# Performance work log

Measured on AMD Instinct MI355X. Metric: run time of the kernel, lower is better.

Reference implementation:

```python
import math
import jax, jax.numpy as jnp
from jax import lax

D_MODEL = 2048
BATCH = 4
SEQ = 2048
DEPTH = 4
DEC_BATCH = 128
DEC_SEQ = 1

N_AB = (DEPTH + 1) // 2
N_C = DEPTH // 2
D_A = D_MODEL // 2
GS_A = 16
G_A = D_A // GS_A
N_A = 64
D_B = D_MODEL // 2
K_B = 128
H_B = D_B // K_B
V_B = D_B // H_B
D_IN_AB = D_A + 4 * D_B
CHUNK_B = 64
D_RNN = (D_MODEL * 4 // 3) // 256 * 256
NB_C = 16
BS_C = D_RNN // NB_C
CONV_W = 4
LRU_C = 8.0
D_FF = (D_MODEL * 8 // 3) // 128 * 128
N_MOD = 9
EPS = 1e-6


def rmsnorm(x, w):
    xf = x.astype(jnp.float32)
    y = xf * lax.rsqrt(jnp.mean(xf * xf, axis=-1, keepdims=True) + EPS)
    return (y * w.astype(jnp.float32)).astype(x.dtype)


def modulate(h, shift, scale):
    return h * (1.0 + scale) + shift


def swiglu(h, w_gu, w_d):
    gate, up = jnp.split(h @ w_gu, 2, axis=-1)
    return (jax.nn.silu(gate) * up) @ w_d


def cmul(ar, ai, br, bi):
    return ar * br - ai * bi, ar * bi + ai * br


def complex_linear_scan(ar, ai, br, bi):
    def combine(e1, e2):
        a1r, a1i, b1r, b1i = e1
        a2r, a2i, b2r, b2i = e2
        nar, nai = cmul(a2r, a2i, a1r, a1i)
        tr, ti = cmul(a2r, a2i, b1r, b1i)
        return nar, nai, tr + b2r, ti + b2i
    return lax.associative_scan(combine, (ar, ai, br, bi), axis=1)


def real_linear_scan(a, b):
    def combine(e1, e2):
        a1, b1 = e1
        a2, b2 = e2
        return a1 * a2, a2 * b1 + b2
    return lax.associative_scan(combine, (a, b), axis=1)[1]


def s5_mixer(u, h0_re, h0_im, lam_re, lam_im, b_re, b_im, c_re, c_im, d_skip, log_step, w_glu, b_glu):
    f32 = jnp.float32
    Bsz, L, _ = u.shape
    uf = u.astype(f32).reshape(Bsz, L, G_A, GS_A)
    step = jnp.exp(log_step.astype(f32))[:, None]
    lr, li = lam_re.astype(f32), lam_im.astype(f32)
    mag = jnp.exp(lr * step)
    abar_r, abar_i = mag * jnp.cos(li * step), mag * jnp.sin(li * step)
    den = lr * lr + li * li
    pr, pim = abar_r - 1.0, abar_i
    zr = (pr * lr + pim * li) / den
    zi = (pim * lr - pr * li) / den
    bbr, bbi = cmul(zr[..., None], zi[..., None], b_re.astype(f32), b_im.astype(f32))
    xr = jnp.einsum("blgk,gnk->blgn", uf, bbr)
    xi = jnp.einsum("blgk,gnk->blgn", uf, bbi)
    ir, ii = cmul(abar_r, abar_i, h0_re.astype(f32), h0_im.astype(f32))
    xr = xr.at[:, 0].add(ir)
    xi = xi.at[:, 0].add(ii)
    ar = jnp.broadcast_to(abar_r, xr.shape)
    ai = jnp.broadcast_to(abar_i, xr.shape)
    _, _, hr, hi = complex_linear_scan(ar, ai, xr, xi)
    y = (jnp.einsum("blgn,gkn->blgk", hr, c_re.astype(f32))
         - jnp.einsum("blgn,gkn->blgk", hi, c_im.astype(f32)))
    y = y.reshape(Bsz, L, D_A) + d_skip.astype(f32) * u.astype(f32)
    y = jax.nn.gelu(y).astype(u.dtype)
    out = y * jax.nn.sigmoid(y @ w_glu + b_glu)
    return out, hr[:, -1].astype(h0_re.dtype), hi[:, -1].astype(h0_im.dtype)


def hgrn2_mixer(q, fz, iv, g, s0, lb, gnorm_w):
    f32 = jnp.float32
    Bsz, L, _ = q.shape
    lbf = lb.astype(f32)
    log_f = jnp.logaddexp(jnp.log(lbf), jnp.log1p(-lbf) + jax.nn.log_sigmoid(fz.astype(f32)))
    k = -jnp.expm1(log_f)
    C = min(CHUNK_B, L)
    n_chunks = -(-L // C)
    pad = n_chunks * C - L

    def to_chunks(t):
        t = jnp.pad(t.astype(f32), ((0, 0), (0, pad), (0, 0)))
        return t.reshape(Bsz, n_chunks, C, H_B, -1).transpose(1, 0, 3, 2, 4)

    qc, kc, vc, gc = to_chunks(q), to_chunks(k), to_chunks(iv), to_chunks(log_f)
    causal = jnp.tril(jnp.ones((C, C), dtype=bool))[:, :, None]

    def chunk_step(S, inp):
        qb, kb, vb, lfb = inp
        G = jnp.cumsum(lfb, axis=2)
        diff = G[:, :, :, None, :] - G[:, :, None, :, :]
        decay = jnp.exp(jnp.where(causal, diff, -jnp.inf))
        scores = jnp.einsum("bhtk,bhsk,bhtsk->bhts", qb, kb, decay)
        o = (jnp.einsum("bhts,bhsv->bhtv", scores, vb)
             + jnp.einsum("bhtk,bhkv->bhtv", qb * jnp.exp(G), S))
        G_last = G[:, :, -1:, :]
        S_new = (jnp.exp(G_last[:, :, 0, :, None]) * S
                 + jnp.einsum("bhsk,bhsv->bhkv", kb * jnp.exp(G_last - G), vb))
        return S_new, o

    S_fin, o = lax.scan(chunk_step, s0.astype(f32), (qc, kc, vc, gc))
    o = o.transpose(1, 0, 3, 2, 4).reshape(Bsz, n_chunks * C, H_B, V_B)[:, :L]
    o = o * lax.rsqrt(jnp.mean(o * o, axis=-1, keepdims=True) + EPS) * gnorm_w.astype(f32)
    o = o * jax.nn.silu(g.astype(f32).reshape(Bsz, L, H_B, V_B))
    return o.reshape(Bsz, L, D_B).astype(q.dtype), S_fin.astype(s0.dtype)


def block_diag(x, w, b):
    xb = x.reshape(x.shape[0], x.shape[1], NB_C, BS_C)
    return jnp.einsum("blnj,njk->blnk", xb, w).reshape(x.shape) + b


def rglru_block(h, conv_buf, h0, w_in_c, conv_w, conv_b, w_ga, b_ga, w_gx, b_gx, lru_lambda, w_out_c):
    f32 = jnp.float32
    gate_br, xr = jnp.split(h @ w_in_c, 2, axis=-1)
    L = xr.shape[1]
    xp = jnp.concatenate([conv_buf.astype(xr.dtype), xr], axis=1)
    xc = conv_b + xp[:, 0:L] * conv_w[0]
    for j in range(1, CONV_W):
        xc = xc + xp[:, j:j + L] * conv_w[j]
    new_buf = xp[:, L:]
    r = jax.nn.sigmoid(block_diag(xc, w_ga, b_ga).astype(f32))
    ig = jax.nn.sigmoid(block_diag(xc, w_gx, b_gx).astype(f32))
    log_a = LRU_C * r * jax.nn.log_sigmoid(lru_lambda.astype(f32))
    a = jnp.exp(log_a)
    bterm = jnp.sqrt(-jnp.expm1(2.0 * log_a)) * ig * xc.astype(f32)
    bterm = bterm.at[:, 0].add(a[:, 0] * h0.astype(f32))
    hs = real_linear_scan(a, bterm)
    y = (jax.nn.gelu(gate_br.astype(f32)) * hs).astype(h.dtype) @ w_out_c
    return y, new_buf.astype(conv_buf.dtype), hs[:, -1].astype(h0.dtype)


def run_group(x, c, s5_re0, s5_im0, hgrn0, lru0, conv0, P):
    Bsz = x.shape[0]
    lb_all = jnp.cumsum(jax.nn.softmax(P["hg_lb_logits"].astype(jnp.float32), axis=0), axis=0)
    lb_all = lb_all - lb_all[0:1]
    sc = jax.nn.silu(c)
    s5r_l, s5i_l, hg_l, lru_l, conv_l = [], [], [], [], []
    for l in range(DEPTH):
        j = l // 2
        m = (sc @ P["w_ada"][l] + P["b_ada"][l]).reshape(Bsz, N_MOD, 1, D_MODEL)
        h = modulate(rmsnorm(x, P["norm_w"][l, 0]), m[:, 0], m[:, 1])
        x = x + 0.5 * m[:, 2] * swiglu(h, P["w_ffn_gu"][l, 0], P["w_ffn_d"][l, 0])
        h = modulate(rmsnorm(x, P["norm_w"][l, 1]), m[:, 3], m[:, 4])
        if l % 2 == 0:
            z = h @ P["w_in_ab"][j]
            u, q, fz, iv, g = jnp.split(z, [D_A, D_A + D_B, D_A + 2 * D_B, D_A + 3 * D_B], axis=-1)
            ya, s5r, s5i = s5_mixer(u, s5_re0[j], s5_im0[j], P["s5_lam_re"][j], P["s5_lam_im"][j],
                                    P["s5_b_re"][j], P["s5_b_im"][j], P["s5_c_re"][j], P["s5_c_im"][j],
                                    P["s5_d"][j], P["s5_log_step"][j], P["s5_w_glu"][j], P["s5_b_glu"][j])
            yb, hgS = hgrn2_mixer(q, fz, iv, g, hgrn0[j], lb_all[j], P["hg_norm_w"][j])
            mix = jnp.concatenate([ya, yb], axis=-1) @ P["w_out_ab"][j]
            s5r_l.append(s5r)
            s5i_l.append(s5i)
            hg_l.append(hgS)
        else:
            mix, cb, hl = rglru_block(h, conv0[j], lru0[j], P["w_in_c"][j], P["conv_w"][j], P["conv_b"][j],
                                      P["w_gate_a"][j], P["b_gate_a"][j], P["w_gate_x"][j], P["b_gate_x"][j],
                                      P["lru_lambda"][j], P["w_out_c"][j])
            conv_l.append(cb)
            lru_l.append(hl)
        x = x + m[:, 5] * mix
        h = modulate(rmsnorm(x, P["norm_w"][l, 2]), m[:, 6], m[:, 7])
        x = x + 0.5 * m[:, 8] * swiglu(h, P["w_ffn_gu"][l, 1], P["w_ffn_d"][l, 1])
    y = rmsnorm(x, P["final_norm_w"])
    return y, jnp.stack(s5r_l), jnp.stack(s5i_l), jnp.stack(hg_l), jnp.stack(lru_l), jnp.stack(conv_l)


def setup_inputs(seed: int = 0) -> dict:
    key = jax.random.key(seed)
    ks = iter(jax.random.split(key, 64))
    f32 = jnp.float32

    def nrm(shape, scale):
        return jax.random.normal(next(ks), shape, f32) * scale

    n_idx = jnp.arange(N_A, dtype=f32)
    a0 = jax.random.uniform(next(ks), (N_C, D_RNN), f32, 0.9, 0.999)
    p = a0 ** (1.0 / LRU_C)
    return {
        "x_prompt": nrm((BATCH, SEQ, D_MODEL), 1.0),
        "x_sample": nrm((DEC_BATCH, DEC_SEQ, D_MODEL), 1.0),
        "state_s5_re": nrm((N_AB, DEC_BATCH, G_A, N_A), 0.1),
        "state_s5_im": nrm((N_AB, DEC_BATCH, G_A, N_A), 0.1),
        "state_hgrn": nrm((N_AB, DEC_BATCH, H_B, K_B, V_B), 0.5),
        "state_lru": nrm((N_C, DEC_BATCH, D_RNN), 0.5),
        "state_conv": nrm((N_C, DEC_BATCH, CONV_W - 1, D_RNN), 1.0),
        "c_prompt": nrm((BATCH, D_MODEL), 1.0),
        "c_sample": nrm((DEC_BATCH, D_MODEL), 1.0),
        "norm_w": 1.0 + nrm((DEPTH, 3, D_MODEL), 0.02),
        "final_norm_w": 1.0 + nrm((D_MODEL,), 0.02),
        "w_ada": nrm((DEPTH, D_MODEL, N_MOD * D_MODEL), 0.5 * D_MODEL ** -0.5),
        "b_ada": nrm((DEPTH, N_MOD * D_MODEL), 0.02),
        "w_ffn_gu": nrm((DEPTH, 2, D_MODEL, 2 * D_FF), D_MODEL ** -0.5),
        "w_ffn_d": nrm((DEPTH, 2, D_FF, D_MODEL), D_FF ** -0.5),
        "w_in_ab": nrm((N_AB, D_MODEL, D_IN_AB), D_MODEL ** -0.5),
        "s5_lam_re": -0.5 * (1.0 + nrm((N_AB, G_A, N_A), 0.01)),
        "s5_lam_im": math.pi * n_idx + nrm((N_AB, G_A, N_A), 0.01),
        "s5_b_re": nrm((N_AB, G_A, N_A, GS_A), (2 * GS_A) ** -0.5),
        "s5_b_im": nrm((N_AB, G_A, N_A, GS_A), (2 * GS_A) ** -0.5),
        "s5_c_re": nrm((N_AB, G_A, GS_A, N_A), N_A ** -0.5),
        "s5_c_im": nrm((N_AB, G_A, GS_A, N_A), N_A ** -0.5),
        "s5_d": nrm((N_AB, D_A), 0.5),
        "s5_log_step": jax.random.uniform(next(ks), (N_AB, G_A), f32, math.log(1e-3), math.log(1e-1)),
        "s5_w_glu": nrm((N_AB, D_A, D_A), D_A ** -0.5),
        "s5_b_glu": nrm((N_AB, D_A), 0.02),
        "hg_lb_logits": nrm((N_AB, D_B), 0.1),
        "hg_norm_w": 1.0 + nrm((N_AB, V_B), 0.02),
        "w_out_ab": nrm((N_AB, D_A + D_B, D_MODEL), (D_A + D_B) ** -0.5),
# ... rest of the reference not shown
```

## Files before the change

kernel.hip:

```cpp
#include <hip/hip_runtime.h>
#include <cstdio>
#include <cstdint>

namespace pg8 {
#define PG8_LAS __attribute__((address_space(3)))
typedef unsigned short bf16_t;
typedef short bf16x8 __attribute__((ext_vector_type(8)));
typedef float f32x4 __attribute__((ext_vector_type(4)));
typedef unsigned u32x4 __attribute__((ext_vector_type(4)));
constexpr int BM = 256, BK = 64, HALF = 128, HTB = HALF * BK * 2  , STAGE_BYTES = 8 * HTB, NXCD = 8, WGM = 8;

__host__ __device__ __forceinline__ int lds_byte(int r, int c) { const int st = (r >> 4) * 2 + (c >> 5), rr = r & 15, cc = c & 31, ob = rr * 64 + cc * 2; return st * 1024 + (ob ^ (((ob >> 9) & 1) << 5)); }
__host__ __device__ __forceinline__ void stage_rc(int b, int& R, int& C) { const int st = b / 1024, sb = b % 1024, swz = sb ^ (((sb >> 9) & 1) << 5); R = (st >> 1) * 16 + swz / 64; C = (st & 1) * 32 + (swz % 64) / 2; }
__host__ __device__ __forceinline__ int perm32(int rho) { const int n = rho >> 4, i = rho & 15; return 8 * (i >> 2) + 4 * n + (i & 3); }

struct Unit { int pm, pn, ks; };
struct Gemm { const bf16_t* A; const bf16_t* Bt; int lda, ldb, K; };

struct StaticOrder {
    int nM, nN, nwg, G, c;
    __host__ __device__ void init(int nM_, int nN_, int G_, int c_) { nM = nM_; nN = nN_; nwg = nM * nN; G = G_; c = c_; }
    __host__ __device__ bool next(int i, Unit& u) const {
        const long L = (long)i * G + c; if (L >= nwg) return false;
        int wgid = (int)L; { const int q = nwg / NXCD, r = nwg % NXCD, xcd = wgid % NXCD, off = wgid / NXCD; wgid = (xcd < r ? xcd * (q + 1) : r * (q + 1) + (xcd - r) * q) + off; }
// ... 362 lines not shown
        for (int ai = 0; ai < 2; ++ai) { f32x4 xv[4][2][2];
#pragma unroll
            for (int m = 0; m < 4; ++m)
#pragma unroll
                for (int bj = 0; bj < 2; ++bj)
#pragma unroll
                    for (int n = 0; n < 2; ++n) xv[m][bj][n] = *(const f32x4*)(xb + (size_t)(ai * 128 + m * 16) * D + bj * 128 + n * 16);
#pragma unroll
            for (int m = 0; m < 4; ++m)
#pragma unroll
                for (int bj = 0; bj < 2; ++bj)
#pragma unroll
                    for (int n = 0; n < 2; ++n) *(f32x4*)(xb + (size_t)(ai * 128 + m * 16) * D + bj * 128 + n * 16) = xv[m][bj][n] + g[bj][n] * acc[ai][bj][m][n];
            asm volatile("" ::: "memory"); }
    }
};
struct EpiResPart {
    static constexpr bool PERM = false, AFTER_DRAIN = false;
    float* P; const float* mod; float scale;
    __device__ __forceinline__ void operator()(const f32x4 (&acc)[2][2][4][2], const Unit& u, int wr, int wc, int fr, int fq) const {
        const int row0 = u.pm * 256 + wr * 64 + fr, col0 = u.pn * 256 + wc * 32 + 4 * fq;
#pragma unroll
        for (int m = 0; m < 4; ++m) { const int row = row0 + m * 16;
            if (row < TT) { float* pp = P + ((size_t)u.ks * 128 + (row - TP)) * D + col0; const float* mp = mod + (size_t)mrow_of(row) * MODLD + col0;
#pragma unroll
                for (int bj = 0; bj < 2; ++bj)
#pragma unroll
                    for (int n = 0; n < 2; ++n) { const f32x4 g = *(const f32x4*)(mp + bj * 128 + n * 16); *(f32x4*)(pp + bj * 128 + n * 16) = (g * scale) * acc[0][bj][m][n]; } }
            asm volatile("" ::: "memory"); }
    }
};
struct EpiInC {
    static constexpr bool PERM = true, AFTER_DRAIN = false;
    bf16* GB; float* XR;
    __device__ __forceinline__ void operator()(const f32x4 (&acc)[2][2][4][2], const Unit& u, int wr, int wc, int fr, int fq) const {
        const int row0 = u.pm * 256 + wr * 64 + fr;
        if (u.pn < 10) { const int col0 = u.pn * 256 + wc * 32 + 8 * fq;
#pragma unroll
            for (int ai = 0; ai < 2; ++ai)
#pragma unroll
                for (int m = 0; m < 4; ++m) { bf16* rowp = GB + (size_t)(row0 + ai * 128 + m * 16) * DRNN + col0;
#pragma unroll
                    for (int bj = 0; bj < 2; ++bj) { const f32x4 v0 = acc[ai][bj][m][0], v1 = acc[ai][bj][m][1];
                        u32x4 w; w.x = cvt_pk_bf16(fgelu(v0[0]), fgelu(v0[1])); w.y = cvt_pk_bf16(fgelu(v0[2]), fgelu(v0[3])); w.z = cvt_pk_bf16(fgelu(v1[0]), fgelu(v1[1])); w.w = cvt_pk_bf16(fgelu(v1[2]), fgelu(v1[3]));
                        *(u32x4*)(rowp + bj * 128) = w; } }
        } else { const int col0 = (u.pn - 10) * 256 + wc * 32 + 8 * fq;
#pragma unroll
            for (int ai = 0; ai < 2; ++ai)
#pragma unroll
                for (int m = 0; m < 4; ++m) { float* rowp = XR + (size_t)(row0 + ai * 128 + m * 16) * DRNN + col0;
#pragma unroll
                    for (int bj = 0; bj < 2; ++bj) { *(f32x4*)(rowp + bj * 128) = acc[ai][bj][m][0]; *(f32x4*)(rowp + bj * 128 + 4) = acc[ai][bj][m][1]; } }
        }
    }
};
struct EpiGlu {
    static constexpr bool PERM = true, AFTER_DRAIN = false;
    bf16* O; const bf16* YA; const float* bias;
    __device__ __forceinline__ void operator()(const f32x4 (&acc)[2][2][4][2], const Unit& u, int wr, int wc, int fr, int fq) const {
        const int row0 = u.pm * 256 + wr * 64 + fr, col0 = u.pn * 256 + wc * 32 + 8 * fq;
        f32x4 bv[2][2];
#pragma unroll
        for (int bj = 0; bj < 2; ++bj)
#pragma unroll
            for (int n = 0; n < 2; ++n) bv[bj][n] = *(const f32x4*)(bias + col0 + bj * 128 + 4 * n);
#pragma unroll
        for (int ai = 0; ai < 2; ++ai)
#pragma unroll
            for (int m = 0; m < 4; ++m) { const size_t row = (size_t)(row0 + ai * 128 + m * 16);
#pragma unroll
                for (int bj = 0; bj < 2; ++bj) { const u32x4 yv = *(const u32x4*)(YA + row * DA + col0 + bj * 128);
                    const f32x4 v0 = acc[ai][bj][m][0] + bv[bj][0], v1 = acc[ai][bj][m][1] + bv[bj][1];
                    u32x4 w; w.x = cvt_pk_bf16(bflo(yv.x) * fsigmoid(v0[0]), bfhi(yv.x) * fsigmoid(v0[1])); w.y = cvt_pk_bf16(bflo(yv.y) * fsigmoid(v0[2]), bfhi(yv.y) * fsigmoid(v0[3]));
                    w.z = cvt_pk_bf16(bflo(yv.z) * fsigmoid(v1[0]), bfhi(yv.z) * fsigmoid(v1[1])); w.w = cvt_pk_bf16(bflo(yv.w) * fsigmoid(v1[2]), bfhi(yv.w) * fsigmoid(v1[3]));
                    *(u32x4*)(O + row * D + col0 + bj * 128) = w; }
                asm volatile("" ::: "memory"); }
    }
};
__device__ __forceinline__ float em1_neg(float x) { float p = fmaf(x, 1.0f / 720.0f, 1.0f / 120.0f); p = fmaf(p, x, 1.0f / 24.0f); p = fmaf(p, x, 1.0f / 6.0f); p = fmaf(p, x, 0.5f); p = fmaf(p, x, 1.0f); p *= x;
    return x > -0.25f ? p : __expf(x) - 1.0f; }
struct EpiGate {
    static constexpr bool PERM = false, AFTER_DRAIN = false;
    unsigned* AB; const float* XC; const float* bga; const float* bgx; const float* ll;
    __device__ __forceinline__ void operator()(const f32x4 (&acc)[2][2][4][2], const Unit& u, int wr, int wc, int fr, int fq) const {
        const int row0 = u.pm * 256 + wr * 64 + fr, ch0 = u.pn * 128 + wc * 32 + 4 * fq;
#pragma unroll
        for (int n = 0; n < 2; ++n) { const f32x4 ba = *(const f32x4*)(bga + ch0 + 16 * n), bx = *(const f32x4*)(bgx + ch0 + 16 * n), lv = *(const f32x4*)(ll + ch0 + 16 * n);
#pragma unroll
            for (int ai = 0; ai < 2; ++ai)
#pragma unroll
                for (int m = 0; m < 4; ++m) { const int row = row0 + ai * 128 + m * 16;
                    if (row < TT) { const size_t off = (size_t)row * DRNN + ch0 + 16 * n; const f32x4 xc = *(const f32x4*)(XC + off); u32x4 o;
#pragma unroll
                        for (int i = 0; i < 4; ++i) { const float r = fsigmoid(acc[ai][0][m][n][i] + ba[i]), ig = fsigmoid(acc[ai][1][m][n][i] + bx[i]);
                            const float la = r * lv[i]; o[i] = cvt_pk_bf16(la, sqrtf(fmaxf(-em1_neg(2.0f * la), 0.0f)) * ig * xc[i]); }
                        *(u32x4*)(AB + off) = o; }
                    asm volatile("" ::: "memory"); } }
    }
};


struct Args { const float* in[N_IN]; float* out; unsigned char* ws; int lo, hi; };
typedef const __attribute__((address_space(4))) unsigned long long* kargp_t;
__device__ __forceinline__ kargp_t kargs() { kargp_t p = (kargp_t)__builtin_amdgcn_kernarg_segment_ptr(); asm volatile("" : "+s"(p)); return p; }
#define INP(i) ((const float*)kargs()[(i)])
#define OUTP ((float*)kargs()[N_IN])
#define WSP ((unsigned char*)kargs()[N_IN + 1])
struct Frame { LAS unsigned char* lds; int tid, lane, wave, vcu, G, gw, NGW, gt, NT, bx; };

__device__ __forceinline__ void tr_item(const float* W, int ldw, int k0, int n0, bf16* WT, int ldk, int drow0, int lane) {
    const int n4 = (lane & 15) * 4, kg = lane >> 4; f32x4 v[2][8];
#pragma unroll
    for (int kh = 0; kh < 2; ++kh) { const float* src = W + (size_t)(k0 + kh * 32 + kg * 8) * ldw + n0 + n4;
#pragma unroll
        for (int i = 0; i < 8; ++i) v[kh][i] = __builtin_nontemporal_load((const f32x4*)(src + (size_t)i * ldw)); }
#pragma unroll
    for (int kh = 0; kh < 2; ++kh)
#pragma unroll
        for (int e = 0; e < 4; ++e) { u32x4 o; o.x = cvt_pk_bf16(v[kh][0][e], v[kh][1][e]); o.y = cvt_pk_bf16(v[kh][2][e], v[kh][3][e]); o.z = cvt_pk_bf16(v[kh][4][e], v[kh][5][e]); o.w = cvt_pk_bf16(v[kh][6][e], v[kh][7][e]);
            *(u32x4*)(WT + (size_t)(drow0 + n4 + e) * ldk + k0 + kh * 32 + kg * 8) = o; }
}
constexpr int IT_GU = 32 * 168, IT_D = 84 * 32, IT_INAB = 32 * 80, IT_GLU = 16 * 16, IT_OUTAB = 32 * 32, IT_INC = 32 * 80, IT_OUTC = 40 * 32;
constexpr int NITEMS_CONV = 8 * IT_GU + 8 * IT_D + 2 * IT_INAB + 2 * IT_GLU + 2 * IT_OUTAB + 2 * IT_INC + 2 * IT_OUTC;

__device__ __forceinline__ void conv_item(int it, int lane) {
// ... 12 lines not shown
        tr_item(INP(I_WGLU) + (size_t)idx * 1024 * 1024, 1024, 64 * kb, 64 * nb, (bf16*)(ws + WS_WGLU) + (size_t)idx * 1024 * 1024, 1024, 64 * nb, lane); return; }
    r -= 2 * IT_GLU;
    if (r < 2 * IT_OUTAB) { const int idx = r / IT_OUTAB; r -= idx * IT_OUTAB; const int kb = r / 32, nb = r % 32;
        tr_item(INP(I_WOUTAB) + (size_t)idx * 2048 * 2048, 2048, 64 * kb, 64 * nb, (bf16*)(ws + WS_WOUTAB) + (size_t)idx * 2048 * 2048, 2048, 64 * nb, lane); return; }
    r -= 2 * IT_OUTAB;
    if (r < 2 * IT_INC) { const int idx = r / IT_INC; r -= idx * IT_INC; const int kb = r / 80, nb = r % 80;
        tr_item(INP(I_WINC) + (size_t)idx * 2048 * 5120, 5120, 64 * kb, 64 * nb, (bf16*)(ws + WS_WINC) + (size_t)idx * 5120 * 2048, 2048, 64 * nb, lane); return; }
    r -= 2 * IT_INC;
    { const int idx = r / IT_OUTC; r -= idx * IT_OUTC; const int kb = r / 32, nb = r % 32;
      tr_item(INP(I_WOUTC) + (size_t)idx * 2560 * 2048, 2048, 64 * kb, 64 * nb, (bf16*)(ws + WS_WOUTC) + (size_t)idx * 2048 * 2560, 2560, 64 * nb, lane); }
}

constexpr int IT_LAYER = 2 * IT_GU + 2 * IT_D + IT_INAB + IT_GLU + IT_OUTAB;
static_assert(IT_LAYER == 2 * IT_GU + 2 * IT_D + IT_INC + IT_OUTC && 4 * IT_LAYER == NITEMS_CONV, "per-layer conversion item counts");
__device__ __forceinline__ void conv_ordered(int oi, int lane) {
    const int l = oi / IT_LAYER, j = l >> 1; int r = oi - l * IT_LAYER; int kind_base;
    const int B_D = 8 * IT_GU, B_INAB = B_D + 8 * IT_D, B_GLU = B_INAB + 2 * IT_INAB, B_OUTAB = B_GLU + 2 * IT_GLU, B_INC = B_OUTAB + 2 * IT_OUTAB, B_OUTC = B_INC + 2 * IT_INC;
    if (r < IT_GU) kind_base = (2 * l) * IT_GU;
    else if ((r -= IT_GU) < IT_D) kind_base = B_D + (2 * l) * IT_D;
    else { r -= IT_D;
        if ((l & 1) == 0) {
            if (r < IT_INAB) kind_base = B_INAB + j * IT_INAB;
            else if ((r -= IT_INAB) < IT_GLU) kind_base = B_GLU + j * IT_GLU;
            else if ((r -= IT_GLU) < IT_OUTAB) kind_base = B_OUTAB + j * IT_OUTAB;
            else { r -= IT_OUTAB; if (r < IT_GU) kind_base = (2 * l + 1) * IT_GU; else { r -= IT_GU; kind_base = B_D + (2 * l + 1) * IT_D; } }
        } else {
            if (r < IT_INC) kind_base = B_INC + j * IT_INC;
            else if ((r -= IT_INC) < IT_OUTC) kind_base = B_OUTC + j * IT_OUTC;
            else { r -= IT_OUTC; if (r < IT_GU) kind_base = (2 * l + 1) * IT_GU; else { r -= IT_GU; kind_base = B_D + (2 * l + 1) * IT_D; } }
        }
    }
    conv_item(kind_base + r, lane);
}
constexpr int CONV_IPW = 4;
constexpr int SLOT_GU = (256 - 106) * 8 * CONV_IPW, SLOT_IN = (256 - 148) * 8 * CONV_IPW;
constexpr int SLOT_LAYER = 2 * SLOT_GU + SLOT_IN;
constexpr int CONV_PRO = 4 * IT_LAYER - 3 * SLOT_LAYER > IT_LAYER ? 4 * IT_LAYER - 3 * SLOT_LAYER : IT_LAYER;
static_assert(CONV_PRO >= IT_LAYER && CONV_PRO + SLOT_LAYER >= 2 * IT_LAYER && CONV_PRO + 2 * SLOT_LAYER >= 3 * IT_LAYER && CONV_PRO + 3 * SLOT_LAYER >= 4 * IT_LAYER, "every layer's weights are converted before the layer starts");
__device__ __forceinline__ void conv_slot(const Frame& F, int l, int slot, int first_idle) {
    if (l >= 3 || F.bx < first_idle) return;
    const int start = CONV_PRO + l * SLOT_LAYER + (slot == 0 ? 0 : slot == 1 ? SLOT_GU : SLOT_GU + SLOT_IN), n = (slot == 1 ? SLOT_IN : SLOT_GU), nw = (256 - first_idle) * 8, w = (F.bx - first_idle) * 8 + F.wave;
    for (int q = 0; q < CONV_IPW; ++q) { const int it = start + q * nw + w; if (q * nw + w < n && it < NITEMS_CONV) conv_ordered(it, F.lane); }
}

__device__ __forceinline__ void phase_ada(const Frame& F, int item0, int istride) {
    unsigned char* ws = WSP; const bf16* SC = (const bf16*)(ws + WS_SC); float* MOD = (float*)(ws + WS_MOD);
    const int r = F.lane & 15, kq = F.lane >> 4;
    for (int item = item0; item < 1152; item += istride) { const int l = item / 288, n0 = (item % 288) * 64;
        const float* W = INP(I_WADA) + (size_t)l * 2048 * NMODW + (size_t)(kq * 8) * NMODW + n0 + 4 * r; const bf16* sp = SC + (size_t)r * D + kq * 8;
        f32x4 acc[9][4];
#pragma unroll
        for (int bt = 0; bt < 9; ++bt)
#pragma unroll
            for (int e = 0; e < 4; ++e) acc[bt][e] = (f32x4){0.f, 0.f, 0.f, 0.f};
#pragma unroll 2
        for (int ks = 0; ks < 64; ++ks) { f32x4 w[8];
#pragma unroll
            for (int i = 0; i < 8; ++i) w[i] = __builtin_nontemporal_load((const f32x4*)(W + (size_t)(ks * 32 + i) * NMODW));
            pg8::bf16x8 wb[4];
#pragma unroll
            for (int e = 0; e < 4; ++e) { u32x4 o; o.x = cvt_pk_bf16(w[0][e], w[1][e]); o.y = cvt_pk_bf16(w[2][e], w[3][e]); o.z = cvt_pk_bf16(w[4][e], w[5][e]); o.w = cvt_pk_bf16(w[6][e], w[7][e]); wb[e] = __builtin_bit_cast(pg8::bf16x8, o); }
#pragma unroll
            for (int bt = 0; bt < 9; ++bt) { const pg8::bf16x8 sa = *(const pg8::bf16x8*)(sp + (size_t)(bt * 16) * D + ks * 32);
#pragma unroll
                for (int e = 0; e < 4; ++e) acc[bt][e] = __builtin_amdgcn_mfma_f32_16x16x32_bf16(wb[e], sa, acc[bt][e], 0, 0, 0); }
        }
        const float* bias = INP(I_BADA) + (size_t)l * NMODW + n0 + 16 * kq; f32x4 bv[4];
// ... 301 lines not shown
        for (int vt = 0; vt < 8; ++vt) { const int cv = h * 128 + vt * 16 + 4 * kq; const u32x2 gv = *(const u32x2*)(Z + (size_t)row * DIN + 4096 + cv); const f32x4 gw = *(const f32x4*)(INP(I_HGNW) + j * 128 + vt * 16 + 4 * kq);
            u32x2 y; y.x = cvt_pk_bf16(o[vt][0] * rs * gw[0] * fsilu(bflo(gv.x)), o[vt][1] * rs * gw[1] * fsilu(bfhi(gv.x))); y.y = cvt_pk_bf16(o[vt][2] * rs * gw[2] * fsilu(bflo(gv.y)), o[vt][3] * rs * gw[3] * fsilu(bfhi(gv.y)));
            *(u32x2*)(MIX + (size_t)row * D + 1024 + cv) = y; }
    }
}
__device__ __forceinline__ void hgrn_sample(const Frame& F, int j) {
    const bf16* Z = (const bf16*)(WSP + WS_Z); bf16* MIX = (bf16*)(WSP + WS_MIX); const float* LB = (const float*)(WSP + WS_LB) + j * 1024;
    LAS float* fb = (LAS float*)F.lds; LAS float* kb = fb + 128; LAS float* qb = kb + 128; LAS float* vb = qb + 128; LAS float* gb = vb + 128; LAS float* red = gb + 128; LAS float* POL = red + 128;
    const int tid = F.tid, v4 = (tid & 31) * 4, kq = tid >> 5;
    for (int item = F.vcu; item < 1024; item += F.G) { const int b = item >> 3, h = item & 7, row = TP + b;
        __syncthreads();
        if (tid < 128) { const bf16* zr = Z + (size_t)row * DIN + h * 128 + tid; const float lb = LB[h * 128 + tid];
            const float q = __uint_as_float((unsigned)zr[1024] << 16), fz = __uint_as_float((unsigned)zr[2048] << 16), iv = __uint_as_float((unsigned)zr[3072] << 16), g = __uint_as_float((unsigned)zr[4096] << 16);
            const float s = fsigmoid(fz); fb[tid] = lb + (1.0f - lb) * s; kb[tid] = (1.0f - lb) * (1.0f - s); qb[tid] = q; vb[tid] = iv; gb[tid] = g; }
        __syncthreads();
        const f32x4 vv = *(const LAS f32x4*)(vb + v4); f32x4 po = (f32x4){0.f, 0.f, 0.f, 0.f};
        const size_t sbase = (size_t)((j * 128 + b) * 8 + h) * 128 * 128;
#pragma unroll
        for (int i = 0; i < 8; ++i) { const int k = kq + 16 * i; const f32x4 s0 = *(const f32x4*)(INP(I_HG) + sbase + (size_t)k * 128 + v4);
            const f32x4 s1 = s0 * fb[k] + vv * kb[k]; *(f32x4*)(OUTP + O_SHG + sbase + (size_t)k * 128 + v4) = s1; po += s1 * qb[k]; }
        *(LAS f32x4*)(POL + kq * 128 + v4) = po;
        __syncthreads();
        float o = 0.f;
        if (tid < 128) {
#pragma unroll
            for (int i = 0; i < 16; ++i) o += POL[i * 128 + tid];
            const float ss = wave_sum(o * o); if (F.lane == 0) red[F.wave] = ss; }
        __syncthreads();
        if (tid < 128) { const float rs = 1.0f / sqrtf((red[0] + red[1]) * (1.0f / 128.0f) + EPS); const float y = o * rs * INP(I_HGNW)[j * 128 + tid] * fsilu(gb[tid]);
            MIX[(size_t)row * D + 1024 + h * 128 + tid] = (bf16)(cvt_pk_bf16(y, 0.f) & 0xffffu); }
    }
    __syncthreads();
}
__device__ __forceinline__ void lru_conv(const Frame& F, int j) {
    const float* XR = (const float*)(WSP + WS_XR); float* XC = (float*)(WSP + WS_XC); bf16* XCB = (bf16*)(WSP + WS_XCB);
    const float* cw = INP(I_CONVW) + (size_t)j * 4 * DRNN; const float* cb = INP(I_CONVB) + (size_t)j * DRNN;
    for (int i = F.gt; i < TT * 640; i += F.NT) { const int row = i / 640, c4 = (i % 640) * 4;
        const f32x4 w0 = *(const f32x4*)(cw + c4), w1 = *(const f32x4*)(cw + DRNN + c4), w2 = *(const f32x4*)(cw + 2 * DRNN + c4), w3 = *(const f32x4*)(cw + 3 * DRNN + c4);
        const f32x4 x3 = *(const f32x4*)(XR + (size_t)row * DRNN + c4); f32x4 x0, x1, x2; const f32x4 zero = (f32x4){0.f, 0.f, 0.f, 0.f};
        if (row < TP) { const int t = row & 2047, b = row >> 11;
            x2 = t >= 1 ? *(const f32x4*)(XR + (size_t)(row - 1) * DRNN + c4) : zero; x1 = t >= 2 ? *(const f32x4*)(XR + (size_t)(row - 2) * DRNN + c4) : zero; x0 = t >= 3 ? *(const f32x4*)(XR + (size_t)(row - 3) * DRNN + c4) : zero;
            if (t >= 2045) *(f32x4*)(OUTP + O_PCONV + (size_t)((j * 4 + b) * 3 + (t - 2045)) * DRNN + c4) = x3;
        } else { const int b = row - TP; const float* cbuf = INP(I_CONV) + (size_t)(j * 128 + b) * 3 * DRNN + c4;
            x0 = *(const f32x4*)cbuf; x1 = *(const f32x4*)(cbuf + DRNN); x2 = *(const f32x4*)(cbuf + 2 * DRNN);
            float* ob = OUTP + O_SCONV + (size_t)(j * 128 + b) * 3 * DRNN + c4; *(f32x4*)ob = x1; *(f32x4*)(ob + DRNN) = x2; *(f32x4*)(ob + 2 * DRNN) = x3; }
        const f32x4 xc = *(const f32x4*)(cb + c4) + x0 * w0 + x1 * w1 + x2 * w2 + x3 * w3;
        *(f32x4*)(XC + (size_t)row * DRNN + c4) = xc; u32x2 w; w.x = cvt_pk_bf16(xc[0], xc[1]); w.y = cvt_pk_bf16(xc[2], xc[3]); *(u32x2*)(XCB + (size_t)row * DRNN + c4) = w; }
}
__device__ __forceinline__ void lru_scan1(const Frame& F) {
    const unsigned* AB = (const unsigned*)(WSP + WS_AA); float* P = (float*)(WSP + WS_LRUP);
    for (int i = F.gt; i < 4 * 16 * 1280; i += F.NT) { const int cp = i % 1280, bc = i / 1280; const size_t base = (size_t)(bc * 128) * DRNN + 2 * cp;
        f32x2 L = (f32x2){0.f, 0.f}, Bv = (f32x2){0.f, 0.f};
#pragma unroll 8
        for (int t = 0; t < 128; ++t) { const u32x2 w = *(const u32x2*)(AB + base + (size_t)t * DRNN); const f32x2 la = (f32x2){bflo(w.x), bflo(w.y)}, bv = (f32x2){bfhi(w.x), bfhi(w.y)};
            L += la; Bv = (f32x2){__expf(la[0]), __expf(la[1])} * Bv + bv; }
        *(f32x4*)(P + (size_t)i * 4) = (f32x4){__expf(L[0]), __expf(L[1]), Bv[0], Bv[1]}; }
}
__device__ __forceinline__ void lru_scan2(const Frame& F, int j) {
    const unsigned* AB = (const unsigned*)(WSP + WS_AA); const float* P = (const float*)(WSP + WS_LRUP);
    const bf16* GB = (const bf16*)(WSP + WS_Z); bf16* MIX = (bf16*)(WSP + WS_MIX);
    for (int i = F.gt; i < 4 * 16 * 1280; i += F.NT) { const int cp = i % 1280, bc = i / 1280, c = bc & 15, b = bc >> 4; const size_t base = (size_t)(bc * 128) * DRNN + 2 * cp;
        f32x2 h = (f32x2){0.f, 0.f};
        for (int cc = 0; cc < c; ++cc) { const f32x4 pv = *(const f32x4*)(P + (size_t)((b * 16 + cc) * 1280 + cp) * 4); h = (f32x2){pv[0], pv[1]} * h + (f32x2){pv[2], pv[3]}; }
#pragma unroll 8
        for (int t = 0; t < 128; ++t) { const size_t o = base + (size_t)t * DRNN; const u32x2 w = *(const u32x2*)(AB + o); const unsigned gw = *(const unsigned*)(GB + o);
            h = (f32x2){__expf(bflo(w.x)), __expf(bflo(w.y))} * h + (f32x2){bfhi(w.x), bfhi(w.y)}; *(unsigned*)(MIX + o) = cvt_pk_bf16(bflo(gw) * h[0], bfhi(gw) * h[1]); }
        if (c == 15) *(f32x2*)(OUTP + O_PLRU + (size_t)(j * 4 + b) * DRNN + 2 * cp) = h; }
    for (int i = F.gt; i < TS * 1280; i += F.NT) { const int cp = i % 1280, b = i / 1280; const size_t o = (size_t)(TP + b) * DRNN + 2 * cp;
        const u32x2 w = *(const u32x2*)(AB + o); const f32x2 h0 = *(const f32x2*)(INP(I_LRU) + (size_t)(j * 128 + b) * DRNN + 2 * cp); const unsigned gw = *(const unsigned*)(GB + o);
        const f32x2 h = (f32x2){__expf(bflo(w.x)), __expf(bflo(w.y))} * h0 + (f32x2){bfhi(w.x), bfhi(w.y)}; *(f32x2*)(OUTP + O_SLRU + (size_t)(j * 128 + b) * DRNN + 2 * cp) = h; *(unsigned*)(MIX + o) = cvt_pk_bf16(bflo(gw) * h[0], bfhi(gw) * h[1]); }
}

#define GEMM_CALL(EpiT, OrdT, E, Aptr, Bptr, LDA, LDB, KK, NM, NN) do { pg8::Gemm g_{(const pg8::bf16_t*)(Aptr), (const pg8::bf16_t*)(Bptr), (LDA), (LDB), (KK)}; OrdT S_; S_.init((NM), (NN), F.G, F.bx); \
    pg8::gemm_phase<EpiT, OrdT, false, true>(F.lds, g_, S_, (E), F.tid); } while (0)
#define GEMM_RES(MODP, SCALE, Aptr, Bptr, LDK, NSPL) do { { EpiRes E{(float*)(ws + WS_X), (MODP), (SCALE)}; GEMM_CALL(EpiRes, pg8::StaticOrder, E, Aptr, Bptr, LDK, LDK, LDK, 32, 8); } \
    { EpiResPart E2{(float*)(ws + WS_PART), (MODP), (SCALE)}; pg8::Gemm g_{(const pg8::bf16_t*)(Aptr), (const pg8::bf16_t*)(Bptr), (LDK), (LDK), (LDK) / (NSPL)}; pg8::SplitKOrder S_; S_.init(32, 8, (NSPL), (LDK) / (NSPL), F.G, F.bx); \
      pg8::gemm_phase<EpiResPart, pg8::SplitKOrder, true, true>(F.lds, g_, S_, E2, F.tid); } } while (0)
__device__ __forceinline__ Frame make_frame(LAS unsigned char* lds, int wid) {
    Frame F; F.lds = lds; int ln = (int)__builtin_amdgcn_mbcnt_hi(~0u, __builtin_amdgcn_mbcnt_lo(~0u, 0u)); asm volatile("" : "+v"(ln)); int bx = blockIdx.x; asm volatile("" : "+s"(bx));
    F.lane = ln; F.wave = wid; F.tid = wid * 64 + ln; F.G = gridDim.x; F.bx = bx;
    F.vcu = (F.G % 8 == 0) ? (bx % 8) * (F.G / 8) + bx / 8 : bx;
    F.gw = F.vcu * NWAVES + F.wave; F.NGW = F.G * NWAVES; F.gt = F.vcu * NTHR + F.tid; F.NT = F.G * NTHR; return F;
}
__global__ void __launch_bounds__(NTHR, 2) fwd_kernel(Args a_unused) {
    extern __shared__ __attribute__((aligned(16))) unsigned char lds_raw[];
    LAS unsigned char* const lds = (LAS unsigned char*)lds_raw;
    volatile LAS unsigned* MISC = (volatile LAS unsigned*)(lds + MISC_OFF);
    for (int u = threadIdx.x; u < (LDS_BYTES - 131072) / 4; u += NTHR) ((LAS unsigned*)(lds + 131072))[u] = 0u;
    __syncthreads();
    int wid0 = __builtin_amdgcn_readfirstlane((int)threadIdx.x >> 6); asm volatile("" : "+s"(wid0)); const int wid = wid0;
    XcdBarrier bar = xcd_barrier_post((unsigned*)(WSP + WS_CTL) + CW_BAR, MISC + 8, wid);
    const int lo = (int)(unsigned)kargs()[N_IN + 2], hi = (int)(unsigned)(kargs()[N_IN + 2] >> 32); int ph = 0;
#define PH_BEGIN if (ph >= lo && ph < hi) { const Frame F = make_frame(lds, wid); unsigned char* const ws = WSP;
#define PH_END } if (ph >= lo && ph + 1 < hi) xcd_barrier(bar); ++ph;

    PH_BEGIN phase_prologue(F); PH_END
    PH_BEGIN phase_ada_conv(F); PH_END

    for (int l = 0; l < 4; ++l) {
        const int j = l >> 1;
#define MODL ((const float*)(ws + WS_MOD) + (size_t)l * NMODW)
        for (int s = 0; s < 2; ++s) {
            if (s == 1) {
                PH_BEGIN phase_norm(F, l, 1, 7); PH_END
                if ((l & 1) == 0) {
                    PH_BEGIN { EpiBf16 E{(bf16*)(ws + WS_Z), DIN}; GEMM_CALL(EpiBf16, pg8::StaticOrder, E, ws + WS_H, ws + WS_WINAB + (size_t)j * 5120 * 2048 * 2, 2048, 2048, 2048, NPAN, 20); conv_slot(F, l, 1, 148); } PH_END
                    PH_BEGIN s5_sample(F, j); __syncthreads(); hgrn_h1(F, j); hgrn_sample(F, j); PH_END
                    PH_BEGIN hgrn_h2(F, j); s5_fused(F, j); PH_END
                    PH_BEGIN hgrn_h3(F, j); PH_END
                    PH_BEGIN { EpiGlu E{(bf16*)(ws + WS_MIX), (const bf16*)(ws + WS_YA), INP(I_BGLU) + j * 1024}; GEMM_CALL(EpiGlu, pg8::StaticOrder, E, ws + WS_YA, ws + WS_WGLU + (size_t)j * 1024 * 1024 * 2, 1024, 1024, 1024, NPAN, 4); } PH_END
                    PH_BEGIN GEMM_RES(MODL + 5 * D, 1.0f, ws + WS_MIX, ws + WS_WOUTAB + (size_t)j * 2048 * 2048 * 2, 2048, 4); PH_END
                } else {
                    PH_BEGIN { EpiInC E{(bf16*)(ws + WS_Z), (float*)(ws + WS_XR)}; GEMM_CALL(EpiInC, pg8::StaticOrder, E, ws + WS_H, ws + WS_WINC + (size_t)j * 5120 * 2048 * 2, 2048, 2048, 2048, NPAN, 20); conv_slot(F, l, 1, 148); } PH_END
                    PH_BEGIN lru_conv(F, j); PH_END
                    PH_BEGIN { EpiGate E{(unsigned*)(ws + WS_AA), (const float*)(ws + WS_XC), INP(I_BGA) + j * DRNN, INP(I_BGX) + j * DRNN, (const float*)(ws + WS_LL) + j * DRNN};
                               GEMM_CALL(EpiGate, pg8::GateOrder, E, ws + WS_XCB, ws + WS_WGATE + (size_t)j * 5120 * 2560 * 2, 2560, 2560, 384, NPAN, 20); } PH_END
                    PH_BEGIN lru_scan1(F); PH_END
                    PH_BEGIN lru_scan2(F, j); PH_END
                    PH_BEGIN GEMM_RES(MODL + 5 * D, 1.0f, ws + WS_MIX, ws + WS_WOUTC + (size_t)j * 2048 * 2560 * 2, 2560, 5); PH_END
                }
            }
            PH_BEGIN phase_norm(F, l, s == 0 ? 0 : 2, s == 0 ? (l == 0 ? 0 : 7) : ((l & 1) ? 5 : 4)); PH_END
            PH_BEGIN { EpiGU E{(bf16*)(ws + WS_HID)}; GEMM_CALL(EpiGU, pg8::StaticOrder, E, ws + WS_H, ws + WS_WGU + (size_t)(l * 2 + s) * 10752 * 2048 * 2, 2048, 2048, 2048, NPAN, 42); conv_slot(F, l, s == 0 ? 0 : 2, 106); } PH_END
            PH_BEGIN GEMM_RES(MODL + (s == 0 ? 2 : 8) * D, 0.5f, ws + WS_HID, ws + WS_WD + (size_t)(l * 2 + s) * 2048 * 5376 * 2, 5376, 7); PH_END
        }
    }
    PH_BEGIN phase_final(F, 7); PH_END
}
constexpr int N_PHASES = 2 + 4 * (3 + 1 + 3) + 2 * 6 + 2 * 6 + 1;

extern "C" void kernel_launch(void* const* d_in, const int* in_sizes, int n_in, void* d_out, int out_size, void* d_ws, size_t ws_size, hipStream_t stream) {
    static int grid = 0;
    if (grid == 0) {
        if (n_in != N_IN || (size_t)out_size != O_END || ws_size < WS_END) { fprintf(stderr, "kernel_launch: unexpected shapes: n_in %d out %d ws %zu (need %zu)\n", n_in, out_size, ws_size, (size_t)WS_END); grid = -1; return; }
        int dev = 0, cus = 0, per_cu = 0;
        if (hipGetDevice(&dev) != hipSuccess || hipDeviceGetAttribute(&cus, hipDeviceAttributeMultiprocessorCount, dev) != hipSuccess) { grid = -1; return; }
        if (hipFuncSetAttribute((const void*)fwd_kernel, hipFuncAttributeMaxDynamicSharedMemorySize, LDS_BYTES) != hipSuccess) { fprintf(stderr, "kernel_launch: hipFuncSetAttribute failed\n"); grid = -1; return; }
        if (hipOccupancyMaxActiveBlocksPerMultiprocessor(&per_cu, (const void*)fwd_kernel, NTHR, LDS_BYTES) != hipSuccess || per_cu < 1) { fprintf(stderr, "kernel_launch: occupancy query says %d\n", per_cu); }
        (void)hipGetLastError();
        grid = cus;
    }
    if (grid < 0) return;
    (void)hipMemsetAsync((char*)d_ws + WS_CTL, 0, CTL_BYTES, stream);
    Args a{};
    for (int i = 0; i < N_IN; ++i) a.in[i] = (const float*)d_in[i];
    a.out = (float*)d_out; a.ws = (unsigned char*)d_ws;
#ifndef MK_PER_PHASE
    a.lo = 0; a.hi = N_PHASES;
// ... 6 lines not shown
```

Baseline: 7.039 ms.

## Store RG-LRU pre-conv and conv outputs in bf16, retune conv slots, flip GEMM flag

The in-projection epilogue for the RG-LRU branch now writes the x branch as bf16 instead of fp32. The causal conv reads bf16, processes 8 channels per thread and no longer writes an fp32 conv output. The gate epilogue reads the bf16 conv result instead. This cuts workspace traffic in the conv and gate phases, at the cost of extra rounding before the conv and in the gate's multiplicand. The change also raises conv items per slot from 4 to 5 and switches the first template flag of gemm_phase to true for all GEMM_CALL uses.

After: 6.822 ms. -3.1%, faster.

```diff
diff --git a/kernel.hip b/kernel.hip
--- a/kernel.hip
+++ b/kernel.hip
@@ -418,26 +418,20 @@
 };
 struct EpiInC {
     static constexpr bool PERM = true, AFTER_DRAIN = false;
-    bf16* GB; float* XR;
+    bf16* GB; bf16* XR;
     __device__ __forceinline__ void operator()(const f32x4 (&acc)[2][2][4][2], const Unit& u, int wr, int wc, int fr, int fq) const {
-        const int row0 = u.pm * 256 + wr * 64 + fr;
-        if (u.pn < 10) { const int col0 = u.pn * 256 + wc * 32 + 8 * fq;
-#pragma unroll
-            for (int ai = 0; ai < 2; ++ai)
-#pragma unroll
-                for (int m = 0; m < 4; ++m) { bf16* rowp = GB + (size_t)(row0 + ai * 128 + m * 16) * DRNN + col0;
-#pragma unroll
-                    for (int bj = 0; bj < 2; ++bj) { const f32x4 v0 = acc[ai][bj][m][0], v1 = acc[ai][bj][m][1];
-                        u32x4 w; w.x = cvt_pk_bf16(fgelu(v0[0]), fgelu(v0[1])); w.y = cvt_pk_bf16(fgelu(v0[2]), fgelu(v0[3])); w.z = cvt_pk_bf16(fgelu(v1[0]), fgelu(v1[1])); w.w = cvt_pk_bf16(fgelu(v1[2]), fgelu(v1[3]));
-                        *(u32x4*)(rowp + bj * 128) = w; } }
-        } else { const int col0 = (u.pn - 10) * 256 + wc * 32 + 8 * fq;
-#pragma unroll
-            for (int ai = 0; ai < 2; ++ai)
-#pragma unroll
-                for (int m = 0; m < 4; ++m) { float* rowp = XR + (size_t)(row0 + ai * 128 + m * 16) * DRNN + col0;
-#pragma unroll
-                    for (int bj = 0; bj < 2; ++bj) { *(f32x4*)(rowp + bj * 128) = acc[ai][bj][m][0]; *(f32x4*)(rowp + bj * 128 + 4) = acc[ai][bj][m][1]; } }
-        }
+        const int row0 = u.pm * 256 + wr * 64 + fr; const bool gate = u.pn < 10; bf16* base = gate ? GB : XR; const int col0 = (gate ? u.pn : u.pn - 10) * 256 + wc * 32 + 8 * fq;
+#pragma unroll
+        for (int ai = 0; ai < 2; ++ai)
+#pragma unroll
+            for (int m = 0; m < 4; ++m) { bf16* rowp = base + (size_t)(row0 + ai * 128 + m * 16) * DRNN + col0;
+#pragma unroll
+                for (int bj = 0; bj < 2; ++bj) { f32x4 v0 = acc[ai][bj][m][0], v1 = acc[ai][bj][m][1];
+                    if (gate) {
+#pragma unroll
+                        for (int i = 0; i < 4; ++i) { v0[i] = fgelu(v0[i]); v1[i] = fgelu(v1[i]); } }
+                    u32x4 w; w.x = cvt_pk_bf16(v0[0], v0[1]); w.y = cvt_pk_bf16(v0[2], v0[3]); w.z = cvt_pk_bf16(v1[0], v1[1]); w.w = cvt_pk_bf16(v1[2], v1[3]);
+                    *(u32x4*)(rowp + bj * 128) = w; } }
     }
 };
 struct EpiGlu {
@@ -467,7 +461,7 @@
     return x > -0.25f ? p : __expf(x) - 1.0f; }
 struct EpiGate {
     static constexpr bool PERM = false, AFTER_DRAIN = false;
-    unsigned* AB; const float* XC; const float* bga; const float* bgx; const float* ll;
+    unsigned* AB; const bf16* XC; const float* bga; const float* bgx; const float* ll;
     __device__ __forceinline__ void operator()(const f32x4 (&acc)[2][2][4][2], const Unit& u, int wr, int wc, int fr, int fq) const {
         const int row0 = u.pm * 256 + wr * 64 + fr, ch0 = u.pn * 128 + wc * 32 + 4 * fq;
 #pragma unroll
@@ -476,7 +470,7 @@
             for (int ai = 0; ai < 2; ++ai)
 #pragma unroll
                 for (int m = 0; m < 4; ++m) { const int row = row0 + ai * 128 + m * 16;
-                    if (row < TT) { const size_t off = (size_t)row * DRNN + ch0 + 16 * n; const f32x4 xc = *(const f32x4*)(XC + off); u32x4 o;
+                    if (row < TT) { const size_t off = (size_t)row * DRNN + ch0 + 16 * n; const u32x2 xw = *(const u32x2*)(XC + off); const f32x4 xc = (f32x4){bflo(xw.x), bfhi(xw.x), bflo(xw.y), bfhi(xw.y)}; u32x4 o;
 #pragma unroll
                         for (int i = 0; i < 4; ++i) { const float r = fsigmoid(acc[ai][0][m][n][i] + ba[i]), ig = fsigmoid(acc[ai][1][m][n][i] + bx[i]);
                             const float la = r * lv[i]; o[i] = cvt_pk_bf16(la, sqrtf(fmaxf(-em1_neg(2.0f * la), 0.0f)) * ig * xc[i]); }
@@ -555,7 +549,7 @@
     }
     conv_item(kind_base + r, lane);
 }
-constexpr int CONV_IPW = 4;
+constexpr int CONV_IPW = 5;
 constexpr int SLOT_GU = (256 - 106) * 8 * CONV_IPW, SLOT_IN = (256 - 148) * 8 * CONV_IPW;
 constexpr int SLOT_LAYER = 2 * SLOT_GU + SLOT_IN;
 constexpr int CONV_PRO = 4 * IT_LAYER - 3 * SLOT_LAYER > IT_LAYER ? 4 * IT_LAYER - 3 * SLOT_LAYER : IT_LAYER;
@@ -923,20 +917,22 @@
     }
     __syncthreads();
 }
+__device__ __forceinline__ void unpack8(const u32x4 w, float (&x)[8]) { x[0] = bflo(w.x); x[1] = bfhi(w.x); x[2] = bflo(w.y); x[3] = bfhi(w.y); x[4] = bflo(w.z); x[5] = bfhi(w.z); x[6] = bflo(w.w); x[7] = bfhi(w.w); }
 __device__ __forceinline__ void lru_conv(const Frame& F, int j) {
-    const float* XR = (const float*)(WSP + WS_XR); float* XC = (float*)(WSP + WS_XC); bf16* XCB = (bf16*)(WSP + WS_XCB);
+    const bf16* XR = (const bf16*)(WSP + WS_XR); bf16* XCB = (bf16*)(WSP + WS_XCB);
     const float* cw = INP(I_CONVW) + (size_t)j * 4 * DRNN; const float* cb = INP(I_CONVB) + (size_t)j * DRNN;
-    for (int i = F.gt; i < TT * 640; i += F.NT) { const int row = i / 640, c4 = (i % 640) * 4;
-        const f32x4 w0 = *(const f32x4*)(cw + c4), w1 = *(const f32x4*)(cw + DRNN + c4), w2 = *(const f32x4*)(cw + 2 * DRNN + c4), w3 = *(const f32x4*)(cw + 3 * DRNN + c4);
-        const f32x4 x3 = *(const f32x4*)(XR + (size_t)row * DRNN + c4); f32x4 x0, x1, x2; const f32x4 zero = (f32x4){0.f, 0.f, 0.f, 0.f};
-        if (row < TP) { const int t = row & 2047, b = row >> 11;
-            x2 = t >= 1 ? *(const f32x4*)(XR + (size_t)(row - 1) * DRNN + c4) : zero; x1 = t >= 2 ? *(const f32x4*)(XR + (size_t)(row - 2) * DRNN + c4) : zero; x0 = t >= 3 ? *(const f32x4*)(XR + (size_t)(row - 3) * DRNN + c4) : zero;
-            if (t >= 2045) *(f32x4*)(OUTP + O_PCONV + (size_t)((j * 4 + b) * 3 + (t - 2045)) * DRNN + c4) = x3;
-        } else { const int b = row - TP; const float* cbuf = INP(I_CONV) + (size_t)(j * 128 + b) * 3 * DRNN + c4;
-            x0 = *(const f32x4*)cbuf; x1 = *(const f32x4*)(cbuf + DRNN); x2 = *(const f32x4*)(cbuf + 2 * DRNN);
-            float* ob = OUTP + O_SCONV + (size_t)(j * 128 + b) * 3 * DRNN + c4; *(f32x4*)ob = x1; *(f32x4*)(ob + DRNN) = x2; *(f32x4*)(ob + 2 * DRNN) = x3; }
-        const f32x4 xc = *(const f32x4*)(cb + c4) + x0 * w0 + x1 * w1 + x2 * w2 + x3 * w3;
-        *(f32x4*)(XC + (size_t)row * DRNN + c4) = xc; u32x2 w; w.x = cvt_pk_bf16(xc[0], xc[1]); w.y = cvt_pk_bf16(xc[2], xc[3]); *(u32x2*)(XCB + (size_t)row * DRNN + c4) = w; }
+    for (int i = F.gt; i < TT * 320; i += F.NT) { const int row = i / 320, c8 = (i % 320) * 8;
+        float x0[8], x1[8], x2[8], x3[8]; unpack8(*(const u32x4*)(XR + (size_t)row * DRNN + c8), x3);
+        if (row < TP) { const int t = row & 2047, b = row >> 11; const u32x4 z = (u32x4){0u, 0u, 0u, 0u};
+            unpack8(t >= 1 ? *(const u32x4*)(XR + (size_t)(row - 1) * DRNN + c8) : z, x2); unpack8(t >= 2 ? *(const u32x4*)(XR + (size_t)(row - 2) * DRNN + c8) : z, x1); unpack8(t >= 3 ? *(const u32x4*)(XR + (size_t)(row - 3) * DRNN + c8) : z, x0);
+            if (t >= 2045) { float* op = OUTP + O_PCONV + (size_t)((j * 4 + b) * 3 + (t - 2045)) * DRNN + c8; *(f32x4*)op = (f32x4){x3[0], x3[1], x3[2], x3[3]}; *(f32x4*)(op + 4) = (f32x4){x3[4], x3[5], x3[6], x3[7]}; }
+        } else { const int b = row - TP; const float* cbuf = INP(I_CONV) + (size_t)(j * 128 + b) * 3 * DRNN + c8; float* ob = OUTP + O_SCONV + (size_t)(j * 128 + b) * 3 * DRNN + c8;
+#pragma unroll
+            for (int e = 0; e < 8; ++e) { x0[e] = cbuf[e]; x1[e] = cbuf[DRNN + e]; x2[e] = cbuf[2 * DRNN + e]; ob[e] = x1[e]; ob[DRNN + e] = x2[e]; ob[2 * DRNN + e] = x3[e]; } }
+        float xc[8];
+#pragma unroll
+        for (int e = 0; e < 8; ++e) xc[e] = cb[c8 + e] + x0[e] * cw[c8 + e] + x1[e] * cw[DRNN + c8 + e] + x2[e] * cw[2 * DRNN + c8 + e] + x3[e] * cw[3 * DRNN + c8 + e];
+        u32x4 w; w.x = cvt_pk_bf16(xc[0], xc[1]); w.y = cvt_pk_bf16(xc[2], xc[3]); w.z = cvt_pk_bf16(xc[4], xc[5]); w.w = cvt_pk_bf16(xc[6], xc[7]); *(u32x4*)(XCB + (size_t)row * DRNN + c8) = w; }
 }
 __device__ __forceinline__ void lru_scan1(const Frame& F) {
     const unsigned* AB = (const unsigned*)(WSP + WS_AA); float* P = (float*)(WSP + WS_LRUP);
@@ -963,7 +959,7 @@
 }
 
 #define GEMM_CALL(EpiT, OrdT, E, Aptr, Bptr, LDA, LDB, KK, NM, NN) do { pg8::Gemm g_{(const pg8::bf16_t*)(Aptr), (const pg8::bf16_t*)(Bptr), (LDA), (LDB), (KK)}; OrdT S_; S_.init((NM), (NN), F.G, F.bx); \
-    pg8::gemm_phase<EpiT, OrdT, false, true>(F.lds, g_, S_, (E), F.tid); } while (0)
+    pg8::gemm_phase<EpiT, OrdT, true, true>(F.lds, g_, S_, (E), F.tid); } while (0)
 #define GEMM_RES(MODP, SCALE, Aptr, Bptr, LDK, NSPL) do { { EpiRes E{(float*)(ws + WS_X), (MODP), (SCALE)}; GEMM_CALL(EpiRes, pg8::StaticOrder, E, Aptr, Bptr, LDK, LDK, LDK, 32, 8); } \
     { EpiResPart E2{(float*)(ws + WS_PART), (MODP), (SCALE)}; pg8::Gemm g_{(const pg8::bf16_t*)(Aptr), (const pg8::bf16_t*)(Bptr), (LDK), (LDK), (LDK) / (NSPL)}; pg8::SplitKOrder S_; S_.init(32, 8, (NSPL), (LDK) / (NSPL), F.G, F.bx); \
       pg8::gemm_phase<EpiResPart, pg8::SplitKOrder, true, true>(F.lds, g_, S_, E2, F.tid); } } while (0)
@@ -1002,9 +998,9 @@
                     PH_BEGIN { EpiGlu E{(bf16*)(ws + WS_MIX), (const bf16*)(ws + WS_YA), INP(I_BGLU) + j * 1024}; GEMM_CALL(EpiGlu, pg8::StaticOrder, E, ws + WS_YA, ws + WS_WGLU + (size_t)j * 1024 * 1024 * 2, 1024, 1024, 1024, NPAN, 4); } PH_END
                     PH_BEGIN GEMM_RES(MODL + 5 * D, 1.0f, ws + WS_MIX, ws + WS_WOUTAB + (size_t)j * 2048 * 2048 * 2, 2048, 4); PH_END
                 } else {
-                    PH_BEGIN { EpiInC E{(bf16*)(ws + WS_Z), (float*)(ws + WS_XR)}; GEMM_CALL(EpiInC, pg8::StaticOrder, E, ws + WS_H, ws + WS_WINC + (size_t)j * 5120 * 2048 * 2, 2048, 2048, 2048, NPAN, 20); conv_slot(F, l, 1, 148); } PH_END
+                    PH_BEGIN { EpiInC E{(bf16*)(ws + WS_Z), (bf16*)(ws + WS_XR)}; GEMM_CALL(EpiInC, pg8::StaticOrder, E, ws + WS_H, ws + WS_WINC + (size_t)j * 5120 * 2048 * 2, 2048, 2048, 2048, NPAN, 20); conv_slot(F, l, 1, 148); } PH_END
                     PH_BEGIN lru_conv(F, j); PH_END
-                    PH_BEGIN { EpiGate E{(unsigned*)(ws + WS_AA), (const float*)(ws + WS_XC), INP(I_BGA) + j * DRNN, INP(I_BGX) + j * DRNN, (const float*)(ws + WS_LL) + j * DRNN};
+                    PH_BEGIN { EpiGate E{(unsigned*)(ws + WS_AA), (const bf16*)(ws + WS_XCB), INP(I_BGA) + j * DRNN, INP(I_BGX) + j * DRNN, (const float*)(ws + WS_LL) + j * DRNN};
                                GEMM_CALL(EpiGate, pg8::GateOrder, E, ws + WS_XCB, ws + WS_WGATE + (size_t)j * 5120 * 2560 * 2, 2560, 2560, 384, NPAN, 20); } PH_END
                     PH_BEGIN lru_scan1(F); PH_END
                     PH_BEGIN lru_scan2(F, j); PH_END
```
